# Optimization experiments

Measured on AMD Instinct MI355X. Metric: run time of the kernel, lower is better.

## Reference

```python
import math
import jax
import jax.numpy as jnp
from jax import lax

D_MODEL = 1024
BATCH = 8
SEQ = 4096
DEPTH = 2

MEM_LEN = 256
EPS = 1e-6
NEG_INF = -1e30
FORCE_SCORE = 1e4

POOL_WIDTH = D_MODEL // 2
POOL_WINDOWS = (2, 4, 8, 16)
POOL_GROUPS = len(POOL_WINDOWS)
POOL_GROUP_DIM = POOL_WIDTH // POOL_GROUPS
DN_WIDTH = D_MODEL - POOL_WIDTH
DN_HEAD_DIM = 128
DN_HEADS = DN_WIDTH // DN_HEAD_DIM
DN_CONV = 4
DN_CHUNK = 64
A_SIZES = (POOL_WIDTH, DN_WIDTH, DN_WIDTH, DN_WIDTH, DN_WIDTH, DN_HEADS, DN_HEADS)
IN_A_COLS = POOL_WIDTH + 4 * DN_WIDTH + 2 * DN_HEADS

NSA_HEAD_DIM = 64
NSA_HEADS = D_MODEL // NSA_HEAD_DIM
NSA_GROUPS = 4
NSA_REP = NSA_HEADS // NSA_GROUPS
NSA_KV = NSA_GROUPS * NSA_HEAD_DIM
CMP_LEN = 32
CMP_STRIDE = 16
CMP_HIDDEN = 2 * NSA_HEAD_DIM
SLC_LEN = 64
SLC_TOP = 16
WINDOW = 512
NSA_QBLOCK = 32
C_SIZES = (D_MODEL, NSA_KV, NSA_KV, NSA_KV, NSA_KV, NSA_KV, NSA_KV, 3 * NSA_HEADS)
IN_C_COLS = D_MODEL + 6 * NSA_KV + 3 * NSA_HEADS

XA_HEADS = 4
XA_HEAD_DIM = D_MODEL // XA_HEADS
FF_DIM = 4 * D_MODEL

N_EVEN = (DEPTH + 1) // 2
N_ODD = DEPTH // 2


def rmsnorm(x, g):
    xf = x.astype(jnp.float32)
    y = xf * lax.rsqrt(jnp.mean(xf * xf, axis=-1, keepdims=True) + EPS)
    return (y * g.astype(jnp.float32)).astype(x.dtype)


def l2norm(x):
    return x * lax.rsqrt(jnp.sum(x * x, axis=-1, keepdims=True) + EPS)


def alibi_slopes(n_heads):
    h = jnp.arange(1, n_heads + 1, dtype=jnp.float32)
    return jnp.exp2(-8.0 * h / n_heads)


def split_cols(z, sizes):
    outs, start = [], 0
    for n in sizes:
        outs.append(z[..., start:start + n])
        start += n
    return outs


def causal_depthwise_conv(x, w):
    width, ch = w.shape
    return lax.conv_general_dilated(
        x, w[:, None, :].astype(x.dtype), window_strides=(1,), padding=[(width - 1, 0)],
        dimension_numbers=('NWC', 'WIO', 'NWC'), feature_group_count=ch)


def multiscale_pool(u, pool_w, pool_scale):
    b, s, _ = u.shape
    uf = u.astype(jnp.float32)
    pos1 = jnp.arange(1, s + 1, dtype=jnp.float32)[None, :, None]
    outs = []
    for gi, win in enumerate(POOL_WINDOWS):
        ug = uf[..., gi * POOL_GROUP_DIM:(gi + 1) * POOL_GROUP_DIM]
        csum = jnp.pad(jnp.cumsum(ug, axis=1), ((0, 0), (1, 0), (0, 0)))
        lower = jnp.pad(csum, ((0, 0), (win - 1, 0), (0, 0)))[:, :s]
        mean = (csum[:, 1:] - lower) / jnp.minimum(pos1, float(win))
        outs.append(mean - ug)
    y = jnp.stack(outs, axis=2)
    y = jnp.einsum('bsgc,gcd->bsgd', y, pool_w.astype(jnp.float32)).reshape(b, s, POOL_WIDTH)
    return (y * pool_scale.astype(jnp.float32)).astype(u.dtype)


def gated_delta_rule(q, k, v, beta, log_decay):
    b, h, s, dk = q.shape
    dv = v.shape[-1]
    c = DN_CHUNK
    n = s // c
    q = q * (dk ** -0.5)
    q, k, v = (a.reshape(b, h, n, c, a.shape[-1]) for a in (q, k, v))
    beta = beta.reshape(b, h, n, c)
    gc = jnp.cumsum(log_decay.reshape(b, h, n, c), axis=-1)
    causal = jnp.tril(jnp.ones((c, c), dtype=bool))
    strict = jnp.tril(jnp.ones((c, c), dtype=bool), -1)
    diff = gc[..., :, None] - gc[..., None, :]
    decay_mat = jnp.where(causal, jnp.exp(jnp.where(causal, diff, 0.0)), 0.0)
    kb = k * beta[..., None]
    a_low = jnp.where(strict, jnp.einsum('bhnid,bhnjd->bhnij', kb, k) * decay_mat, 0.0)
    eye = jnp.eye(c, dtype=jnp.float32)
    t_mat = lax.linalg.triangular_solve(eye + a_low, jnp.broadcast_to(eye, a_low.shape),
                                        left_side=True, lower=True, unit_diagonal=True)
    w_c = jnp.matmul(t_mat, kb * jnp.exp(gc)[..., None])
    u_c = jnp.matmul(t_mat, v * beta[..., None])
    attn = jnp.where(causal, jnp.einsum('bhnid,bhnjd->bhnij', q, k) * decay_mat, 0.0)

    def step(state, xs):
        q_i, k_i, w_i, u_i, attn_i, gc_i = xs
        v_new = u_i - jnp.matmul(w_i, state)
        o_i = jnp.matmul(q_i * jnp.exp(gc_i)[..., None], state) + jnp.matmul(attn_i, v_new)
        g_last = gc_i[..., -1]
        k_dec = k_i * jnp.exp(g_last[..., None] - gc_i)[..., None]
        state = state * jnp.exp(g_last)[..., None, None] + jnp.einsum('bhcd,bhce->bhde', k_dec, v_new)
        return state, o_i

    xs = tuple(jnp.moveaxis(a, 2, 0) for a in (q, k, w_c, u_c, attn, gc))
    state0 = jnp.zeros((b, h, dk, dv), jnp.float32)
    _, o = lax.scan(step, state0, xs)
    return jnp.moveaxis(o, 0, 2).reshape(b, h, s, dv)


def gated_deltanet(q, k, v, gate, beta_logit, alpha_logit, conv_w, a_log, dt_bias, o_norm):
    b, s, _ = q.shape
    f32 = jnp.float32
    qkv = jax.nn.silu(causal_depthwise_conv(jnp.concatenate([q, k, v], axis=-1), conv_w))
    qkv = jnp.transpose(qkv.astype(f32).reshape(b, s, 3, DN_HEADS, DN_HEAD_DIM), (2, 0, 3, 1, 4))
    qh, kh, vh = l2norm(qkv[0]), l2norm(qkv[1]), qkv[2]
    beta = jnp.transpose(jax.nn.sigmoid(beta_logit.astype(f32)), (0, 2, 1))
    log_decay = -jnp.exp(a_log.astype(f32)) * jax.nn.softplus(alpha_logit.astype(f32) + dt_bias.astype(f32))
    o = gated_delta_rule(qh, kh, vh, beta, jnp.transpose(log_decay, (0, 2, 1)))
    o = jnp.transpose(o, (0, 2, 1, 3))
    o = rmsnorm(o, o_norm) * jax.nn.silu(gate.astype(f32).reshape(b, s, DN_HEADS, DN_HEAD_DIM))
    return o.reshape(b, s, DN_WIDTH).astype(q.dtype)


def pool_delta_mixer(h, w_in, pool_w, pool_scale, conv_w, a_log, dt_bias, o_norm, w_out):
    z = h @ w_in
    u, q, k, v, gate, beta_l, alpha_l = split_cols(z, A_SIZES)
    y_pool = multiscale_pool(u, pool_w, pool_scale)
    y_dn = gated_deltanet(q, k, v, gate, beta_l, alpha_l, conv_w, a_log, dt_bias, o_norm)
    return jnp.concatenate([y_pool, y_dn], axis=-1) @ w_out


def compress_kv(kv, pe, w1, w2):
    b, s, g, d = kv.shape
    n_str = s // CMP_STRIDE
    per = CMP_LEN // CMP_STRIDE
    n_cmp = n_str - per + 1
    c = kv.reshape(b, n_str, CMP_STRIDE, g, d)
    blocks = jnp.concatenate([c[:, j:j + n_cmp] for j in range(per)], axis=2)
    blocks = blocks + pe[None, None, :, None, :].astype(kv.dtype)
    flat = jnp.transpose(blocks, (0, 1, 3, 2, 4)).reshape(b, n_cmp, g, CMP_LEN * d)
    return jax.nn.silu(flat @ w1) @ w2


def nsa_attention(q, kc, vc, ks, vs, kw, vw, gate_logit, pe_k, w1_k, w2_k, pe_v, w1_v, w2_v):
    b, s, _ = q.shape
    dt = q.dtype
    f32 = jnp.float32
    g_, r_, d_ = NSA_GROUPS, NSA_REP, NSA_HEAD_DIM
    qh = q.reshape(b, s, g_, r_, d_)
    ck = compress_kv(kc.reshape(b, s, g_, d_), pe_k, w1_k, w2_k)
    cv = compress_kv(vc.reshape(b, s, g_, d_), pe_v, w1_v, w2_v)
    n_cmp = ck.shape[1]
    n_slc = s // SLC_LEN
    top_n = min(SLC_TOP, n_slc)
    ks_b = jnp.transpose(ks.reshape(b, n_slc, SLC_LEN, g_, d_), (0, 3, 1, 2, 4))
    vs_b = jnp.transpose(vs.reshape(b, n_slc, SLC_LEN, g_, d_), (0, 3, 1, 2, 4))
    kw_p = jnp.pad(kw.reshape(b, s, g_, d_), ((0, 0), (WINDOW, 0), (0, 0), (0, 0)))
    vw_p = jnp.pad(vw.reshape(b, s, g_, d_), ((0, 0), (WINDOW, 0), (0, 0), (0, 0)))
    gates = jax.nn.sigmoid(gate_logit.astype(f32)).reshape(b, s, g_, r_, 3)
    slopes = alibi_slopes(NSA_HEADS).reshape(g_, r_)
    scale = d_ ** -0.5
    c_lo = jnp.arange(n_cmp) * CMP_STRIDE
    cmp_end = c_lo + CMP_LEN - 1
    s_lo = jnp.arange(n_slc) * SLC_LEN
    overlap = jnp.clip(jnp.minimum(c_lo[:, None] + CMP_LEN, s_lo[None, :] + SLC_LEN)
                       - jnp.maximum(c_lo[:, None], s_lo[None, :]), 0, None).astype(f32) / CMP_LEN
    blk = jnp.arange(n_slc)
    in_blk = jnp.arange(SLC_LEN)
    win_off = jnp.arange(WINDOW + NSA_QBLOCK)
    b_idx = jnp.arange(b)[:, None, None, None]
    g_idx = jnp.arange(g_)[None, :, None, None]

    def one_block(i):
        q0 = i * NSA_QBLOCK
        qb = lax.dynamic_slice_in_dim(qh, q0, NSA_QBLOCK, axis=1)
        t = q0 + jnp.arange(NSA_QBLOCK)
        dist_c = (t[:, None] - cmp_end[None, :]).astype(f32)
        ok_c = dist_c >= 0
        sc = jnp.einsum('bqgrd,bcgd->bgrqc', qb, ck).astype(f32) * scale
        sc = jnp.where(ok_c, sc - slopes[:, :, None, None] * dist_c, NEG_INF)
        p_cmp = jnp.where(jnp.any(ok_c, axis=-1)[:, None], jax.nn.softmax(sc, axis=-1), 0.0)
        o_cmp = jnp.einsum('bgrqc,bcgd->bqgrd', p_cmp.astype(dt), cv)
        imp = jnp.einsum('bgrqc,cn->bgqn', p_cmp, overlap)
        cur = t[:, None] // SLC_LEN
        forced = (blk[None, :] == 0) | (blk[None, :] == cur) | (blk[None, :] == cur - 1)
        causal_blk = blk[None, :] * SLC_LEN <= t[:, None]
        imp = jnp.where(forced, FORCE_SCORE, jnp.where(causal_blk, imp, -1.0))
        _, idx = lax.top_k(imp, top_n)
        kg = ks_b[b_idx, g_idx, idx]
        vg = vs_b[b_idx, g_idx, idx]
        dist_s = (t[None, None, :, None, None] - (idx[..., None] * SLC_LEN + in_blk)).astype(f32)
        ss = jnp.einsum('bqgrd,bgqnld->bgrqnl', qb, kg).astype(f32) * scale
        ss = jnp.where(dist_s[:, :, None] >= 0,
                       ss - slopes[None, :, :, None, None, None] * dist_s[:, :, None], NEG_INF)
        p_slc = jax.nn.softmax(ss.reshape(b, g_, r_, NSA_QBLOCK, -1), axis=-1).reshape(ss.shape)
        o_slc = jnp.einsum('bgrqnl,bgqnld->bqgrd', p_slc.astype(dt), vg)
        kwb = lax.dynamic_slice_in_dim(kw_p, q0, WINDOW + NSA_QBLOCK, axis=1)
        vwb = lax.dynamic_slice_in_dim(vw_p, q0, WINDOW + NSA_QBLOCK, axis=1)
        kpos = q0 - WINDOW + win_off
        dist_w = t[:, None] - kpos[None, :]
        ok_w = (dist_w >= 0) & (dist_w < WINDOW) & (kpos[None, :] >= 0)
        sw = jnp.einsum('bqgrd,bkgd->bgrqk', qb, kwb).astype(f32) * scale
        sw = jnp.where(ok_w, sw - slopes[:, :, None, None] * dist_w.astype(f32), NEG_INF)
        p_win = jax.nn.softmax(sw, axis=-1)
        o_win = jnp.einsum('bgrqk,bkgd->bqgrd', p_win.astype(dt), vwb)
        gb = lax.dynamic_slice_in_dim(gates, q0, NSA_QBLOCK, axis=1)
        o = gb[..., 0:1] * o_cmp + gb[..., 1:2] * o_slc + gb[..., 2:3] * o_win
        return o.reshape(b, NSA_QBLOCK, NSA_HEADS * d_).astype(dt)

    out = lax.map(one_block, jnp.arange(s // NSA_QBLOCK))
    return jnp.moveaxis(out, 0, 1).reshape(b, s, NSA_HEADS * d_)
# ... rest of the reference not shown
```

## Files before the change

kernel.hip:

```cpp
#include <hip/hip_runtime.h>
#include <hip/hip_cooperative_groups.h>
#include <cstdio>
#include <cstdint>
namespace cg = cooperative_groups;
namespace pg8 {
#define PG8_LAS __attribute__((address_space(3)))
typedef unsigned short bf16_t;
typedef short bf16x8 __attribute__((ext_vector_type(8)));
typedef float f32x4 __attribute__((ext_vector_type(4)));
typedef unsigned u32x4 __attribute__((ext_vector_type(4)));
constexpr int BM = 256, BK = 64, HALF = 128, HTB = HALF * BK * 2  , STAGE_BYTES = 8 * HTB, NXCD = 8, WGM = 8;

__host__ __device__ __forceinline__ int lds_byte(int r, int c) { const int st = (r >> 4) * 2 + (c >> 5), rr = r & 15, cc = c & 31, ob = rr * 64 + cc * 2; return st * 1024 + (ob ^ (((ob >> 9) & 1) << 5)); }
__host__ __device__ __forceinline__ void stage_rc(int b, int& R, int& C) { const int st = b / 1024, sb = b % 1024, swz = sb ^ (((sb >> 9) & 1) << 5); R = (st >> 1) * 16 + swz / 64; C = (st & 1) * 32 + (swz % 64) / 2; }
__host__ __device__ __forceinline__ int perm32(int rho) { const int n = rho >> 4, i = rho & 15; return 8 * (i >> 2) + 4 * n + (i & 3); }

struct Unit { int pm, pn, ui; };
struct Gemm { const bf16_t* A; const bf16_t* Bt; int M, N, K; };

struct StaticOrder {
    int nM, nN, nwg, G, c;
    __host__ __device__ void init(int M, int N, int G_, int c_) { nM = M / BM; nN = N / BM; nwg = nM * nN; G = G_; c = c_; }
    __host__ __device__ bool next(int i, Unit& u) const {
        const long L = (long)i * G + c; if (L >= nwg) return false;
        int wgid = (int)L; { const int q = nwg / NXCD, r = nwg % NXCD, xcd = wgid % NXCD, off = wgid / NXCD; wgid = (xcd < r ? xcd * (q + 1) : r * (q + 1) + (xcd - r) * q) + off; }
        const int nig = WGM * nN, gid = wgid / nig, fm = gid * WGM, gsz = (nM - fm) < WGM ? (nM - fm) : WGM;
        u.pm = fm + ((wgid % nig) % gsz); u.pn = (wgid % nig) / gsz; u.ui = i; return true;
    }
    __device__ __forceinline__ void a_ready(const Unit&) const {}
    __device__ __forceinline__ void done(const Unit&) const {}
};
__device__ __forceinline__ unsigned cvt_pk_bf16(float lo, float hi) { unsigned r; asm volatile("v_cvt_pk_bf16_f32 %0, %1, %2" : "=v"(r) : "v"(lo), "v"(hi)); return r; }
typedef float f32x2 __attribute__((ext_vector_type(2)));
typedef float f32x2 __attribute__((ext_vector_type(2)));
template <class Epi, class Sched, bool ALIGN_EPI = false, bool SP2 = false>
__device__ __forceinline__ void gemm_phase(PG8_LAS unsigned char* lds, const Gemm g, const Sched& S, const Epi& E) {
    int tid_l = threadIdx.x; asm volatile("" : "+v"(tid_l));
    const int tid = tid_l, wid = __builtin_amdgcn_readfirstlane(tid >> 6), lane = tid & 63, wr = wid >> 2, wc = wid & 3, fr = lane & 15, fq = lane >> 4;
    const int K = g.K, nt = K / BK;
    unsigned voffA[2], voffB[2];
#pragma unroll
    for (int i = 0; i < 2; ++i) { int R, C; stage_rc(tid * 16 + i * 8192, R, C); const int Rb = Epi::PERM ? ((R & ~31) + perm32(R & 31)) : R;
        voffA[i] = (unsigned)(R * K + C) * 2u; voffB[i] = (unsigned)(Rb * K + C) * 2u; }
    const size_t kstep = (size_t)(BK * 2);
    const size_t hstep = (size_t)HALF * K * 2;
    const size_t tstep = 2 * hstep;
    const unsigned ldsw = (unsigned)wid * 1024u;
    const int aoff = lds_byte(wr * 64 + fr, fq * 8), boff = lds_byte(wc * 32 + fr, fq * 8);
#define PG8_SA(b, h) (((b) * 2 + (h)) * HTB)
#define PG8_SB(b, h) ((4 + (b) * 2 + (h)) * HTB)
#define PG8_STAGE(bufoff, gbase, voff) do { _Pragma("unroll") for (int _i = 0; _i < 2; ++_i) \
        __builtin_amdgcn_global_load_lds((const unsigned*)((const char*)(gbase) + (voff)[_i]), (PG8_LAS unsigned*)(lds + (bufoff) + ldsw + _i * 8192), 16, 0, 0); } while (0)
#define PG8_LDA(dst, b, h) do { _Pragma("unroll") for (int m = 0; m < 4; ++m) _Pragma("unroll") for (int k = 0; k < 2; ++k) dst[m][k] = *(const PG8_LAS bf16x8*)(lds + PG8_SA(b, h) + aoff + m * 2048 + k * 1024); } while (0)
#define PG8_LDB(dst, b, h) do { _Pragma("unroll") for (int n = 0; n < 2; ++n) _Pragma("unroll") for (int k = 0; k < 2; ++k) dst[n][k] = *(const PG8_LAS bf16x8*)(lds + PG8_SB(b, h) + boff + n * 2048 + k * 1024); } while (0)
#define PG8_MMA(ai, bj, At, Bt) do { __builtin_amdgcn_s_setprio(1); _Pragma("unroll") for (int m = 0; m < 4; ++m) _Pragma("unroll") for (int n = 0; n < 2; ++n) _Pragma("unroll") for (int k = 0; k < 2; ++k) \
        acc[ai][bj][m][n] = __builtin_amdgcn_mfma_f32_16x16x32_bf16(Bt[n][k], At[m][k], acc[ai][bj][m][n], 0, 0, 0); __builtin_amdgcn_s_setprio(0); } while (0)
#define PG8_WAIT_V(n) asm volatile("s_waitcnt vmcnt(" #n ")" ::: "memory")
#define PG8_WAIT_L(n) asm volatile("s_waitcnt lgkmcnt(" #n ")" ::: "memory")
#define PG8_BAR __builtin_amdgcn_s_barrier()
#define PG8_SCHED __builtin_amdgcn_sched_barrier(0)
    Unit cur, nxt; int ui = 0;
    if (!S.next(0, cur)) return;
    f32x4 acc[2][2][4][2];
#pragma unroll
    for (int a = 0; a < 2; ++a)
#pragma unroll
        for (int b = 0; b < 2; ++b)
#pragma unroll
            for (int m = 0; m < 4; ++m)
#pragma unroll
                for (int n = 0; n < 2; ++n) acc[a][b][m][n] = (f32x4){0.f, 0.f, 0.f, 0.f};
    bf16x8 At[4][2], B0[2][2], B1[2][2];
    const char* cA = (const char*)g.A + (size_t)cur.pm * tstep; const char* cB = (const char*)g.Bt + (size_t)cur.pn * tstep;
    S.a_ready(cur);
    if constexpr (SP2) {
        PG8_STAGE(PG8_SB(0, 0), cB, voffB); PG8_STAGE(PG8_SB(0, 1), cB + hstep, voffB); PG8_STAGE(PG8_SA(0, 0), cA, voffA); PG8_STAGE(PG8_SA(0, 1), cA + hstep, voffA);
        if (wr == 1) PG8_BAR;
        PG8_WAIT_V(2); PG8_BAR;
        PG8_STAGE(PG8_SB(1, 0), cB + kstep, voffB); PG8_STAGE(PG8_SA(1, 0), cA + kstep, voffA); PG8_STAGE(PG8_SB(1, 1), cB + hstep + kstep, voffB);
        PG8_WAIT_V(6); PG8_BAR;
    } else {
        PG8_STAGE(PG8_SB(0, 0), cB, voffB); PG8_STAGE(PG8_SA(0, 0), cA, voffA); PG8_STAGE(PG8_SB(0, 1), cB + hstep, voffB); PG8_STAGE(PG8_SA(0, 1), cA + hstep, voffA);
        if (wr == 1) PG8_BAR;
        PG8_WAIT_V(4); PG8_BAR;
        PG8_STAGE(PG8_SB(1, 0), cB + kstep, voffB); PG8_STAGE(PG8_SA(1, 0), cA + kstep, voffA); PG8_STAGE(PG8_SB(1, 1), cB + hstep + kstep, voffB);
        PG8_WAIT_V(6); PG8_BAR;
    }
    for (;;) {
        const bool has_next = S.next(ui + 1, nxt);
        const char* nA = has_next ? (const char*)g.A + (size_t)nxt.pm * tstep : cA; const char* nB = has_next ? (const char*)g.Bt + (size_t)nxt.pn * tstep : cB;
        for (int t = 0; t < nt; t += 2) {
            const bool last = (t == nt - 2);
            const char* a1 = cA + (size_t)(t + 1) * kstep;
            const char* a2 = last ? nA : cA + (size_t)(t + 2) * kstep; const char* b2 = last ? nB : cB + (size_t)(t + 2) * kstep;
            const char* a3 = a2 + kstep; const char* b3 = b2 + kstep;
            if (last && has_next) S.a_ready(nxt);
            if constexpr (SP2) {
            PG8_LDB(B0, 0, 0); PG8_LDB(B1, 0, 1); PG8_SCHED; PG8_LDA(At, 0, 0); PG8_STAGE(PG8_SA(1, 1), a1 + hstep, voffA);
            PG8_WAIT_V(8); PG8_WAIT_L(0); PG8_BAR; PG8_MMA(0, 0, At, B0); PG8_MMA(0, 1, At, B1); PG8_BAR; PG8_SCHED;
            PG8_LDA(At, 0, 1); PG8_STAGE(PG8_SB(0, 0), b2, voffB); PG8_STAGE(PG8_SB(0, 1), b2 + hstep, voffB); PG8_STAGE(PG8_SA(0, 0), a2, voffA);
            PG8_WAIT_V(8); PG8_WAIT_L(0); PG8_BAR; PG8_MMA(1, 0, At, B0); PG8_MMA(1, 1, At, B1); PG8_BAR; PG8_SCHED;
            PG8_LDB(B0, 1, 0); PG8_LDB(B1, 1, 1); PG8_SCHED; PG8_LDA(At, 1, 0); PG8_STAGE(PG8_SA(0, 1), a2 + hstep, voffA);
            PG8_WAIT_V(8); PG8_WAIT_L(0); PG8_BAR; PG8_MMA(0, 0, At, B0); PG8_MMA(0, 1, At, B1); PG8_BAR; PG8_SCHED;
            PG8_LDA(At, 1, 1); PG8_STAGE(PG8_SB(1, 0), b3, voffB); PG8_STAGE(PG8_SB(1, 1), b3 + hstep, voffB); PG8_STAGE(PG8_SA(1, 0), a3, voffA);
            PG8_WAIT_V(8); PG8_WAIT_L(0); PG8_BAR; PG8_MMA(1, 0, At, B0); PG8_MMA(1, 1, At, B1); PG8_BAR; PG8_SCHED;
            } else {
            PG8_LDB(B0, 0, 0); PG8_SCHED; PG8_LDA(At, 0, 0); PG8_STAGE(PG8_SA(1, 1), a1 + hstep, voffA);
            PG8_WAIT_L(8); PG8_BAR; PG8_WAIT_L(0); PG8_MMA(0, 0, At, B0); PG8_BAR; PG8_SCHED;
            PG8_LDB(B1, 0, 1); PG8_STAGE(PG8_SB(0, 0), b2, voffB);
            PG8_BAR; PG8_WAIT_L(0); PG8_MMA(0, 1, At, B1); PG8_BAR;
            PG8_LDA(At, 0, 1); PG8_STAGE(PG8_SA(0, 0), a2, voffA);
            PG8_BAR; PG8_WAIT_L(0); PG8_MMA(1, 0, At, B0); PG8_BAR; PG8_SCHED;
            PG8_STAGE(PG8_SB(0, 1), b2 + hstep, voffB);
            PG8_WAIT_V(6); PG8_BAR; PG8_MMA(1, 1, At, B1); PG8_BAR;
            PG8_LDB(B0, 1, 0); PG8_SCHED; PG8_LDA(At, 1, 0); PG8_STAGE(PG8_SA(0, 1), a2 + hstep, voffA);
            PG8_WAIT_L(8); PG8_BAR; PG8_WAIT_L(0); PG8_MMA(0, 0, At, B0); PG8_BAR; PG8_SCHED;
            PG8_LDB(B1, 1, 1); PG8_STAGE(PG8_SB(1, 0), b3, voffB);
            PG8_BAR; PG8_WAIT_L(0); PG8_MMA(0, 1, At, B1); PG8_BAR;
            PG8_LDA(At, 1, 1); PG8_STAGE(PG8_SA(1, 0), a3, voffA);
            PG8_BAR; PG8_WAIT_L(0); PG8_MMA(1, 0, At, B0); PG8_BAR; PG8_SCHED;
            PG8_STAGE(PG8_SB(1, 1), b3 + hstep, voffB);
            PG8_WAIT_V(6); PG8_BAR; PG8_MMA(1, 1, At, B1); PG8_BAR;
            }
        }
        if constexpr (ALIGN_EPI) { if (wr == 0) PG8_BAR; }
        if constexpr (!Epi::AFTER_DRAIN) { E(acc, cur, wr, wc, fr, fq); S.done(cur); }
        if (!has_next) break;
#pragma unroll
        for (int a = 0; a < 2; ++a)
#pragma unroll
            for (int b = 0; b < 2; ++b)
#pragma unroll
                for (int m = 0; m < 4; ++m)
#pragma unroll
                    for (int n = 0; n < 2; ++n) acc[a][b][m][n] = (f32x4){0.f, 0.f, 0.f, 0.f};
        cur = nxt; cA = nA; cB = nB; ++ui;
        if constexpr (ALIGN_EPI) { if (wr == 1) PG8_BAR; }
    }
    PG8_WAIT_V(0);
    if constexpr (!ALIGN_EPI) { if (wr == 0) PG8_BAR; }
    PG8_BAR;
    if constexpr (Epi::AFTER_DRAIN) { E.fused(acc, cur, wr, wc, fr, fq, lds, wid, lane); S.done(cur); }
#undef PG8_SA
#undef PG8_SB
#undef PG8_STAGE
#undef PG8_LDA
#undef PG8_LDB
#undef PG8_MMA
#undef PG8_WAIT_V
#undef PG8_WAIT_L
#undef PG8_BAR
#undef PG8_SCHED
}
}
namespace pg8 {
__device__ __forceinline__ float row_rstd(const float* ss, int row) {
    const f32x4* p = (const f32x4*)(ss + (size_t)row * 16);
    const f32x4 a = p[0], b = p[1], c = p[2], d = p[3];
    const float s = (((a[0] + a[1]) + (a[2] + a[3])) + ((b[0] + b[1]) + (b[2] + b[3]))) + (((c[0] + c[1]) + (c[2] + c[3])) + ((d[0] + d[1]) + (d[2] + d[3])));
    return rsqrtf(s * (1.0f / 1024.0f) + 1e-6f);
}
__device__ __forceinline__ u32x4 pack8(f32x4 v0, f32x4 v1) { u32x4 w; w.x = cvt_pk_bf16(v0[0], v0[1]); w.y = cvt_pk_bf16(v0[2], v0[3]); w.z = cvt_pk_bf16(v1[0], v1[1]); w.w = cvt_pk_bf16(v1[2], v1[3]); return w; }

template <int ACT  > struct EpiBf {
    static constexpr bool PERM = true, AFTER_DRAIN = false;
    bf16_t* O; int ldc; const PG8_LAS float* rs; float mul;
    __device__ __forceinline__ void operator()(const f32x4 (&acc)[2][2][4][2], const Unit& u, int wr, int wc, int fr, int fq) const {
        const int row0 = u.pm * BM + wr * 64 + fr, col0 = u.pn * BM + wc * 32 + 8 * fq;
#pragma unroll
        for (int ai = 0; ai < 2; ++ai)
#pragma unroll
            for (int m = 0; m < 4; ++m) { const int row = row0 + ai * HALF + m * 16; const float sc = rs ? mul * rs[256 * u.ui + ai * HALF + wr * 64 + m * 16 + fr] : mul; bf16_t* rowp = O + (size_t)row * ldc + col0;
#pragma unroll
                for (int bj = 0; bj < 2; ++bj) { f32x4 v0 = acc[ai][bj][m][0] * sc, v1 = acc[ai][bj][m][1] * sc;
                    if (ACT == 1) {
#pragma unroll
                        for (int j = 0; j < 4; ++j) { const float a = fmaxf(v0[j], 0.f), b = fmaxf(v1[j], 0.f); v0[j] = a * a; v1[j] = b * b; } }
                    *(u32x4*)(rowp + bj * HALF) = pack8(v0, v1); } }
    }
};
struct EpiF32 {
    static constexpr bool PERM = true, AFTER_DRAIN = false;
    float* C; int ldc;
    __device__ __forceinline__ void operator()(const f32x4 (&acc)[2][2][4][2], const Unit& u, int wr, int wc, int fr, int fq) const {
        const int row0 = u.pm * BM + wr * 64 + fr, col0 = u.pn * BM + wc * 32 + 8 * fq;
#pragma unroll
        for (int ai = 0; ai < 2; ++ai)
#pragma unroll
// ... 36 lines not shown
    static constexpr bool PERM = true, AFTER_DRAIN = false;
    bf16_t* z; float* ba; const PG8_LAS float* rs;
    __device__ __forceinline__ void operator()(const f32x4 (&acc)[2][2][4][2], const Unit& u, int wr, int wc, int fr, int fq) const {
        const int row0 = u.pm * BM + wr * 64 + fr, col0 = u.pn * BM + wc * 32 + 8 * fq;
#pragma unroll
        for (int ai = 0; ai < 2; ++ai)
#pragma unroll
            for (int m = 0; m < 4; ++m) { const int row = row0 + ai * HALF + m * 16; const float sc = rs[256 * u.ui + ai * HALF + wr * 64 + m * 16 + fr];
                if (u.pn < 10) { bf16_t* rowp = z + (size_t)row * 2560 + col0;
#pragma unroll
                    for (int bj = 0; bj < 2; ++bj) *(u32x4*)(rowp + bj * HALF) = pack8(acc[ai][bj][m][0] * sc, acc[ai][bj][m][1] * sc);
                } else if (wc == 0 && fq == 0) { *(f32x4*)(ba + (size_t)row * 8) = acc[ai][0][m][0] * sc; *(f32x4*)(ba + (size_t)row * 8 + 4) = acc[ai][0][m][1] * sc; } }
    }
};
struct EpiInC {
    static constexpr bool PERM = true, AFTER_DRAIN = false;
    bf16_t* q; bf16_t* kv; float* gates; const PG8_LAS float* rs;
    __device__ __forceinline__ void operator()(const f32x4 (&acc)[2][2][4][2], const Unit& u, int wr, int wc, int fr, int fq) const {
        const int row0 = u.pm * BM + wr * 64 + fr, col0 = u.pn * BM + wc * 32 + 8 * fq;
#pragma unroll
        for (int ai = 0; ai < 2; ++ai)
#pragma unroll
            for (int m = 0; m < 4; ++m) { const int row = row0 + ai * HALF + m * 16; const float sc = rs[256 * u.ui + ai * HALF + wr * 64 + m * 16 + fr];
                if (u.pn < 4) { bf16_t* rowp = q + (size_t)row * 1024 + col0;
#pragma unroll
                    for (int bj = 0; bj < 2; ++bj) *(u32x4*)(rowp + bj * HALF) = pack8(acc[ai][bj][m][0] * sc, acc[ai][bj][m][1] * sc);
                } else if (u.pn < 10) { const int b = row >> 12, s = row & 4095;
#pragma unroll
                    for (int bj = 0; bj < 2; ++bj) { const int cp = col0 + bj * HALF - 1024, kind = cp >> 8, g = (cp >> 6) & 3, d = cp & 63;
                        *(u32x4*)(kv + (size_t)kind * ((size_t)32768 * 256) + ((size_t)((b * 4 + g) * 4096 + s)) * 64 + d) = pack8(acc[ai][bj][m][0] * sc, acc[ai][bj][m][1] * sc); }
                } else { const int cl = wc * 32 + 8 * fq; if (cl < 48) { *(f32x4*)(gates + (size_t)row * 48 + cl) = acc[ai][0][m][0] * sc; *(f32x4*)(gates + (size_t)row * 48 + cl + 4) = acc[ai][0][m][1] * sc; } } }
    }
};
}
#define LAS __attribute__((address_space(3)))
typedef unsigned short bf16;
typedef float f32x4 __attribute__((ext_vector_type(4)));
typedef unsigned v4u __attribute__((ext_vector_type(4)));
typedef unsigned v2u __attribute__((ext_vector_type(2)));
typedef short bf16x8 __attribute__((ext_vector_type(8)));
typedef float f32x16 __attribute__((ext_vector_type(16)));
typedef short v4i16 __attribute__((ext_vector_type(4)));
typedef float f32x2_t __attribute__((ext_vector_type(2))); typedef __bf16 bf16x2_t __attribute__((ext_vector_type(2)));
__device__ __forceinline__ unsigned cvtpk(float lo, float hi) { f32x2_t v = {lo, hi}; bf16x2_t b = __builtin_convertvector(v, bf16x2_t); return __builtin_bit_cast(unsigned, b); }

constexpr int NWAVES = 8, NTHR = 512;
constexpr int T = 32768, SEQ = 4096, DM = 1024, FF = 4096;
constexpr int LDS_BYTES = 147456;
constexpr float EPS = 1e-6f;

enum { I_X = 0, I_MEM, I_A_LN, I_A_WIN, I_A_POOLW, I_A_POOLS, I_A_CONV, I_A_ALOG, I_A_DTB, I_A_ONORM, I_A_WOUT,
       I_C_LN, I_C_WIN, I_C_PEK, I_C_W1K, I_C_W2K, I_C_PEV, I_C_W1V, I_C_W2V, I_C_WOUT,
       I_XA_LN, I_XA_MLN, I_XA_WQ, I_XA_WK, I_XA_WV, I_XA_WO, I_FF_LN, I_FF_W1, I_FF_W2, I_FLN, N_IN };

constexpr size_t MiB = (size_t)1 << 20;
constexpr size_t WS_AIN = 0, WS_AOUT = 6 * MiB, WS_CIN = 8 * MiB, WS_COUT = 14 * MiB, WS_XQ = 16 * MiB, WS_XKV = 20 * MiB, WS_XO = 28 * MiB;
constexpr size_t WS_F1 = 32 * MiB, WS_F2 = 48 * MiB, WS_CMPK = 64 * MiB, WS_CMPV = 64 * MiB + 512 * 1024, WS_CBIAS = 65 * MiB;
constexpr size_t WS_MEMH = 66 * MiB, WS_MEMKV = 74 * MiB, WS_SS = 90 * MiB, WS_BA = 92 * MiB, WS_GATES = 93 * MiB, WS_CK = 99 * MiB, WS_CV = 100 * MiB;
constexpr size_t WS_P01K = 101 * MiB, WS_P01V = 109 * MiB, WS_POOLW = 117 * MiB;
constexpr size_t WS_Z = 120 * MiB, WS_Y = 280 * MiB, WS_QXA = 344 * MiB, WS_XH = 408 * MiB, WS_HMID = 120 * MiB, WS_END = 489 * MiB;
constexpr size_t KV_KIND = (size_t)T * 256;

struct Params { const float* in[N_IN]; float* out; unsigned char* ws; int ph_lo, ph_hi; };

__device__ __forceinline__ float bf2f(unsigned v) { return __uint_as_float(v << 16); }
__device__ __forceinline__ unsigned f2bf(float f) { unsigned u = __float_as_uint(f); return (u + 0x7fffu + ((u >> 16) & 1u)) >> 16; }
// ... 2 lines not shown
#pragma unroll
    for (int o = 1; o < 64; o <<= 1) v += __shfl_xor(v, o);
    return v;
}
__device__ __forceinline__ float wave_max(float v) {
#pragma unroll
    for (int o = 1; o < 64; o <<= 1) v = fmaxf(v, __shfl_xor(v, o));
    return v;
}
__device__ __forceinline__ float silu_f(float x) { return x / (1.f + __expf(-x)); }
__device__ __forceinline__ float sigmoid_f(float x) { return 1.f / (1.f + __expf(-x)); }
#define LDS_WAIT() asm volatile("s_waitcnt lgkmcnt(0)" ::: "memory")

__device__ __forceinline__ void transpose_item(const float* W, int K, int N, int ld, const float* gain, bf16* WT, int row_off, LAS float* scr, int item, int lane) {
    const int nblk = N / 32, kb = item / nblk, nb = item % nblk, k0 = 64 * kb, n0 = 32 * nb;
#pragma unroll
    for (int i = 0; i < 8; ++i) { const int kk = 8 * i + (lane >> 3), nn = (lane & 7) * 4; f32x4 v = *(const f32x4*)(W + (size_t)(k0 + kk) * ld + n0 + nn); if (gain) v = v * gain[k0 + kk];
        scr[kk * 33 + nn] = v.x; scr[kk * 33 + nn + 1] = v.y; scr[kk * 33 + nn + 2] = v.z; scr[kk * 33 + nn + 3] = v.w; }
    LDS_WAIT();
    const int c = lane & 7;
#pragma unroll
    for (int j = 0; j < 4; ++j) { const int n = (lane >> 3) + 8 * j; const LAS float* s = scr + (8 * c) * 33 + n;
        v4u o; o.x = pk2(s[0 * 33], s[1 * 33]); o.y = pk2(s[2 * 33], s[3 * 33]); o.z = pk2(s[4 * 33], s[5 * 33]); o.w = pk2(s[6 * 33], s[7 * 33]);
        *(v4u*)(WT + (size_t)(row_off + n0 + n) * K + k0 + 8 * c) = o; }
    LDS_WAIT();
}
#define TJOB(W_, K_, N_, LD_, G_, WT_, RO_) { const int ni_ = ((K_) / 64) * ((N_) / 32); if (r < ni_) { transpose_item((W_), (K_), (N_), (LD_), (G_), (WT_), (RO_), scr, r, lane); continue; } r -= ni_; }

__device__ __forceinline__ void phase_prologue(const Params& P, LAS unsigned char* lds) {
    int tid_l = threadIdx.x; asm volatile("" : "+v"(tid_l)); const int tid = tid_l, lane = tid & 63, wave = tid >> 6;
    const int gw = blockIdx.x * NWAVES + wave, NGW = gridDim.x * NWAVES;
    unsigned char* ws = P.ws;
    LAS float* scr = (LAS float*)(lds + wave * 16384);
    constexpr int NITEMS = 1280 + 512 + 1280 + 512 + 2 * 512 + 4 * 512 + 2 * 512 + 2 * 2048 + 2 * 2048 + 4 * 64;
    for (int it = gw; it < NITEMS; it += NGW) {
        int r = it;
        TJOB(P.in[I_A_WIN], 1024, 2560, 2568, P.in[I_A_LN], (bf16*)(ws + WS_AIN), 0)
        TJOB(P.in[I_A_WOUT], 1024, 1024, 1024, nullptr, (bf16*)(ws + WS_AOUT), 0)
        TJOB(P.in[I_C_WIN], 1024, 2560, 2608, P.in[I_C_LN], (bf16*)(ws + WS_CIN), 0)
        TJOB(P.in[I_C_WOUT], 1024, 1024, 1024, nullptr, (bf16*)(ws + WS_COUT), 0)
        TJOB(P.in[I_XA_WQ], 1024, 1024, 1024, P.in[I_XA_LN], (bf16*)(ws + WS_XQ), 0)
        TJOB(P.in[I_XA_WQ] + 1048576, 1024, 1024, 1024, P.in[I_XA_LN] + 1024, (bf16*)(ws + WS_XQ) + 1048576, 0)
        TJOB(P.in[I_XA_WK], 1024, 1024, 1024, P.in[I_XA_MLN], (bf16*)(ws + WS_XKV), 0)
        TJOB(P.in[I_XA_WV], 1024, 1024, 1024, P.in[I_XA_MLN], (bf16*)(ws + WS_XKV), 1024)
        TJOB(P.in[I_XA_WK] + 1048576, 1024, 1024, 1024, P.in[I_XA_MLN] + 1024, (bf16*)(ws + WS_XKV) + 2097152, 0)
        TJOB(P.in[I_XA_WV] + 1048576, 1024, 1024, 1024, P.in[I_XA_MLN] + 1024, (bf16*)(ws + WS_XKV) + 2097152, 1024)
        TJOB(P.in[I_XA_WO], 1024, 1024, 1024, nullptr, (bf16*)(ws + WS_XO), 0)
        TJOB(P.in[I_XA_WO] + 1048576, 1024, 1024, 1024, nullptr, (bf16*)(ws + WS_XO) + 1048576, 0)
        TJOB(P.in[I_FF_W1], 1024, 4096, 4096, P.in[I_FF_LN], (bf16*)(ws + WS_F1), 0)
        TJOB(P.in[I_FF_W1] + 4194304, 1024, 4096, 4096, P.in[I_FF_LN] + 1024, (bf16*)(ws + WS_F1) + 4194304, 0)
        TJOB(P.in[I_FF_W2], 4096, 1024, 1024, nullptr, (bf16*)(ws + WS_F2), 0)
        TJOB(P.in[I_FF_W2] + 4194304, 4096, 1024, 1024, nullptr, (bf16*)(ws + WS_F2) + 4194304, 0)
        TJOB(P.in[I_C_W1K], 1024, 128, 128, nullptr, (bf16*)(ws + WS_CMPK), 0)
        TJOB(P.in[I_C_W1K] + 131072, 1024, 128, 128, nullptr, (bf16*)(ws + WS_CMPK), 128)
        TJOB(P.in[I_C_W1V], 1024, 128, 128, nullptr, (bf16*)(ws + WS_CMPV), 0)
        TJOB(P.in[I_C_W1V] + 131072, 1024, 128, 128, nullptr, (bf16*)(ws + WS_CMPV), 128)
    }
    const int gt = blockIdx.x * NTHR + tid, NGT = gridDim.x * NTHR;
    for (int i = gt; i < 256 * 1024; i += NGT) { const int k = i >> 8, j = i & 255;
        { float v = 0.f; if (j < 8) v = P.in[I_A_LN][k] * P.in[I_A_WIN][(size_t)k * 2568 + 2560 + j]; ((bf16*)(ws + WS_AIN))[(size_t)(2560 + j) * 1024 + k] = (bf16)f2bf(v); }
        { float v = 0.f; if (j < 48) v = P.in[I_C_LN][k] * P.in[I_C_WIN][(size_t)k * 2608 + 2560 + j]; ((bf16*)(ws + WS_CIN))[(size_t)(2560 + j) * 1024 + k] = (bf16)f2bf(v); } }
    for (int i = gt; i < 4 * 128 * 128; i += NGT) { const int g = i >> 14, d = (i >> 7) & 127, c = i & 127; ((bf16*)(ws + WS_POOLW))[i] = (bf16)f2bf(P.in[I_A_POOLW][(size_t)g * 16384 + c * 128 + d] * P.in[I_A_POOLS][g * 128 + d]); }
    if (gw < 256) { const int n = gw & 127; const float* pe = gw < 128 ? P.in[I_C_PEK] : P.in[I_C_PEV]; const float* w1 = gw < 128 ? P.in[I_C_W1K] : P.in[I_C_W1V];
        float s = 0.f;
#pragma unroll 8
        for (int j = 0; j < 32; ++j) { const int i = lane + 64 * j; s += pe[i] * w1[(size_t)i * 128 + n]; }
        s = wave_sum(s); if (lane == 0) ((float*)(ws + WS_CBIAS))[gw] = s; }
    { bf16* xh = (bf16*)(ws + WS_XH); float* ss = (float*)(ws + WS_SS);
      for (int m = gw; m < T; m += NGW) { const f32x4* xr = (const f32x4*)(P.in[I_X] + (size_t)m * DM) + lane; f32x4 v[4]; float s = 0.f;
#pragma unroll
          for (int j = 0; j < 4; ++j) { v[j] = xr[64 * j]; s += (v[j].x * v[j].x + v[j].y * v[j].y) + (v[j].z * v[j].z + v[j].w * v[j].w); }
          s = wave_sum(s);
          v2u* o8 = (v2u*)(xh + (size_t)m * DM) + lane;
#pragma unroll
          for (int j = 0; j < 4; ++j) { v2u w; w.x = pk2(v[j].x, v[j].y); w.y = pk2(v[j].z, v[j].w); o8[64 * j] = w; }
          if (lane < 16) ss[(size_t)m * 16 + lane] = lane == 0 ? s : 0.f; } }
    { bf16* mh = (bf16*)(ws + WS_MEMH);
      for (int m = gw; m < 2048; m += NGW) { const f32x4* xr = (const f32x4*)(P.in[I_MEM] + (size_t)m * DM) + lane; f32x4 v[4]; float s = 0.f;
#pragma unroll
          for (int j = 0; j < 4; ++j) { v[j] = xr[64 * j]; s += (v[j].x * v[j].x + v[j].y * v[j].y) + (v[j].z * v[j].z + v[j].w * v[j].w); }
          const float rs = rsqrtf(wave_sum(s) * (1.f / DM) + EPS);
          v2u* o8 = (v2u*)(mh + (size_t)m * DM) + lane;
#pragma unroll
          for (int j = 0; j < 4; ++j) { v2u w; w.x = pk2(v[j].x * rs, v[j].y * rs); w.y = pk2(v[j].z * rs, v[j].w * rs); o8[64 * j] = w; } } }
}

__device__ __forceinline__ void phase_final(const Params& P) {
    const int tid = threadIdx.x, lane = tid & 63, wave = tid >> 6;
    const int gw = blockIdx.x * NWAVES + wave, NGW = gridDim.x * NWAVES;
    const float* ss = (const float*)(P.ws + WS_SS); const bf16* xh = (const bf16*)(P.ws + WS_XH);
    for (int m = gw; m < T; m += NGW) { f32x4* orow = (f32x4*)(P.out + (size_t)m * DM); const f32x4* gr = (const f32x4*)P.in[I_FLN];
        const float rs = pg8::row_rstd(ss, m);
#pragma unroll
        for (int j = 0; j < 2; ++j) { const v4u p = *(const v4u*)(xh + (size_t)m * DM + (j * 64 + lane) * 8); const f32x4 g0 = gr[(j * 64 + lane) * 2], g1 = gr[(j * 64 + lane) * 2 + 1];
            orow[(j * 64 + lane) * 2] = (f32x4){bf2f(p.x & 0xffff) * rs * g0.x, bf2f(p.x >> 16) * rs * g0.y, bf2f(p.y & 0xffff) * rs * g0.z, bf2f(p.y >> 16) * rs * g0.w};
            orow[(j * 64 + lane) * 2 + 1] = (f32x4){bf2f(p.z & 0xffff) * rs * g1.x, bf2f(p.z >> 16) * rs * g1.y, bf2f(p.w & 0xffff) * rs * g1.z, bf2f(p.w >> 16) * rs * g1.w}; } }
}
__device__ __forceinline__ void phase_pool(const Params& P, LAS unsigned char* lds) {
    int tid_l = threadIdx.x; asm volatile("" : "+v"(tid_l)); const int tid = tid_l, lane = tid & 63, wave = tid >> 6; const int g = blockIdx.x & 3, win = 2 << g;
    const bf16* z = (const bf16*)(P.ws + WS_Z); bf16* y = (bf16*)(P.ws + WS_Y);
    LAS unsigned short* ur = (LAS unsigned short*)lds;
    LAS unsigned char* yp = lds + 20480;
    const int nt = wave & 3, mt = wave >> 2, q = lane & 31, h = lane >> 5;
    bf16x8 bfr[8];
    { const bf16* bt = (const bf16*)(P.ws + WS_POOLW) + (size_t)g * 16384 + (size_t)(nt * 32 + q) * 128 + 8 * h;
#pragma unroll
      for (int ks = 0; ks < 8; ++ks) bfr[ks] = *(const bf16x8*)(bt + 16 * ks); }
    v4u pre[3];
#define POOL_LOAD(it_) { const int t0_ = ((it_) >> 2) * 64, s0_ = t0_ & (SEQ - 1); _Pragma("unroll") for (int j = 0; j < 3; ++j) { const int p = tid + 512 * j, row = p >> 4, pc = p & 15; pre[j] = (v4u){0u, 0u, 0u, 0u}; \
        if (p < 79 * 16 && s0_ + row - 15 >= 0) pre[j] = *(const v4u*)(z + (size_t)(t0_ + row - 15) * 2560 + g * 128 + pc * 8); } }
    int it = blockIdx.x; if (it < 2048) POOL_LOAD(it)
    for (; it < 2048; it += gridDim.x) { const int t0 = (it >> 2) * 64, s0 = t0 & (SEQ - 1);
#pragma unroll
        for (int j = 0; j < 3; ++j) { const int p = tid + 512 * j; if (p < 79 * 16) *(LAS v4u*)(lds + (p >> 4) * 256 + (p & 15) * 16) = pre[j]; }
        __syncthreads();
        if (it + (int)gridDim.x < 2048) POOL_LOAD(it + (int)gridDim.x)
        { const int c = tid & 127, tq = tid >> 7; float sum = 0.f;
          for (int j = 1; j < win; ++j) sum += bf2f(ur[(tq * 16 + 15 - j) * 128 + c]);
#pragma unroll 4
// ... 745 lines not shown
            const unsigned og = xb_add(&bar[XB_TOP], 1u);
            const unsigned tg = og / nx;
            if (og + 1u == (tg + 1u) * nx) xb_add(&bar[XB_TOPGEN], 1u);
            else XB_SPIN(xb_ld(&bar[XB_TOPGEN]) == tg, bar);
            __builtin_amdgcn_fence(__ATOMIC_ACQUIRE, "agent");
            xb_add(&bar[XB_XGEN(b.x)], 1u);
            asm volatile("s_waitcnt vmcnt(0)" ::: "memory");
        } else {
            XB_SPIN(xb_ld(&bar[XB_XGEN(b.x)]) == gen, bar);
            __builtin_amdgcn_fence(__ATOMIC_ACQUIRE, "agent");
            asm volatile("s_waitcnt vmcnt(0)" ::: "memory");
        }
    }
    __syncthreads();
}

constexpr int LDS_RS_OFF = 131072;
template <class E> __device__ __forceinline__ void run_gemm(LAS unsigned char* lds, const bf16* A, const bf16* Bt, int M, int N, int K, const E& e, const float* ss = nullptr) {
    pg8::Gemm g{A, Bt, M, N, K}; pg8::StaticOrder So; So.init(M, N, (int)gridDim.x, (int)blockIdx.x);
    if (ss) { pg8::Unit u; LAS float* rs = (LAS float*)(lds + LDS_RS_OFF);
        for (int i = 0; So.next(i, u); ++i) { const int r = threadIdx.x; if (r < 256) rs[256 * i + r] = pg8::row_rstd(ss, u.pm * 256 + r); }
        __syncthreads(); }
    pg8::gemm_phase<E, pg8::StaticOrder, true, true>(lds, g, So, e);
}
constexpr int N_PHASES = 22;
#ifndef MK_PER_PHASE
#define MK_PER_PHASE 0
#endif

template <int ph> __device__ __forceinline__ void do_phase(const Params& P, LAS unsigned char* lds) {
    unsigned char* ws = P.ws;
    bf16* xh = (bf16*)(ws + WS_XH); float* ss = (float*)(ws + WS_SS); bf16* yb = (bf16*)(ws + WS_Y); bf16* zb = (bf16*)(ws + WS_Z);
    if constexpr (ph == 0) phase_prologue(P, lds);
    else if constexpr (ph == 1) { pg8::EpiInA e{zb, (float*)(ws + WS_BA), (LAS float*)(lds + LDS_RS_OFF)}; run_gemm(lds, xh, (const bf16*)(ws + WS_AIN), T, 2816, 1024, e, ss);
        { pg8::EpiBf<0> e2{(bf16*)(ws + WS_MEMKV), 4096, nullptr, 1.f}; run_gemm(lds, (const bf16*)(ws + WS_MEMH), (const bf16*)(ws + WS_XKV), 2048, 4096, 1024, e2); } }
    else if constexpr (ph == 2) phase_dna(P, lds);
    else if constexpr (ph == 3) phase_dnb(P, lds);
    else if constexpr (ph == 4) phase_dnc(P, lds);
    else if constexpr (ph == 11) { pg8::EpiInC e{zb, zb + (size_t)T * 1024, (float*)(ws + WS_GATES), (LAS float*)(lds + LDS_RS_OFF)}; run_gemm(lds, xh, (const bf16*)(ws + WS_CIN), T, 2816, 1024, e, ss); }
    else if constexpr (ph == 12) { const int kvs = (int)blockIdx.x >> 5;
        if (kvs < 2) { pg8::EpiF32 e{(float*)(ws + (kvs ? WS_P01V : WS_P01K)), 256};
            pg8::Gemm g{zb + (size_t)T * 1024 + (size_t)kvs * KV_KIND, (const bf16*)(ws + (kvs ? WS_CMPV : WS_CMPK)), 8192, 256, 1024}; pg8::StaticOrder So; So.init(8192, 256, (int)gridDim.x, (int)blockIdx.x & 31);
            pg8::gemm_phase<pg8::EpiF32, pg8::StaticOrder, true, true>(lds, g, So, e);
            pg8::Unit u; So.next(0, u);
            __builtin_amdgcn_fence(__ATOMIC_RELEASE, "agent"); asm volatile("s_waitcnt vmcnt(0)" ::: "memory"); __syncthreads(); __builtin_amdgcn_fence(__ATOMIC_ACQUIRE, "agent"); asm volatile("s_waitcnt vmcnt(0)" ::: "memory");
            cmpfin_bg(P, lds, kvs, u.pm); } }
    else if constexpr (ph == 13) { }
    else if constexpr (ph == 14) phase_nsa(P, lds);
    else if constexpr (ph == 21) phase_final(P);
    else { constexpr int l = ph >= 15 ? 1 : 0, k = ph - (l ? 15 : 5);
        if constexpr (k == 1) {
            { pg8::EpiBf<0> e{(bf16*)(ws + WS_QXA), 1024, (LAS float*)(lds + LDS_RS_OFF), 1.f}; run_gemm(lds, xh, (const bf16*)(ws + WS_XQ) + (size_t)l * 1048576, T, 1024, 1024, e, ss); } }
        else if constexpr (k == 2) phase_xatt(P, lds, l);
        else if constexpr (k == 4) { pg8::EpiBf<1> e{(bf16*)(ws + WS_HMID), 4096, (LAS float*)(lds + LDS_RS_OFF), 1.f}; run_gemm(lds, xh, (const bf16*)(ws + WS_F1) + (size_t)l * 4194304, T, 4096, 1024, e, ss); }
        else { const bf16* A = k == 5 ? (const bf16*)(ws + WS_HMID) : yb; constexpr int K = k == 5 ? 4096 : 1024;
            const bf16* Bt = k == 0 ? (const bf16*)(ws + (l ? WS_COUT : WS_AOUT)) : k == 3 ? (const bf16*)(ws + WS_XO) + (size_t)l * 1048576 : (const bf16*)(ws + WS_F2) + (size_t)l * 4194304;
            if constexpr (ph == 5) { pg8::EpiRes<true> e{xh, ss, P.in[I_X]}; run_gemm(lds, A, Bt, T, 1024, K, e); }
            else { pg8::EpiRes<false> e{xh, ss, nullptr}; run_gemm(lds, A, Bt, T, 1024, K, e); } } }
}
__global__ void __launch_bounds__(NTHR, 2) trunk_fwd(Params P) {
    extern __shared__ __attribute__((aligned(16))) unsigned char lds_raw[];
    LAS unsigned char* lds = (LAS unsigned char*)lds_raw;
    cg::grid_group grid = cg::this_grid();
    const int lo = P.ph_lo, hi = P.ph_hi;
#ifndef PROBE_PH
#define PROBE_PH -1
#endif
    if (threadIdx.x < 2) ((LAS unsigned*)(lds + LDS_CTL_OFF))[threadIdx.x] = 0u;
    __syncthreads();
    const XcdBarrier bar = xcd_barrier_post((unsigned*)(P.ws + WS_CTL), (volatile LAS unsigned*)(lds + LDS_CTL_OFF));
    if (P.ph_lo < 0) grid.sync();
#define SEAM(k) { xcd_barrier(bar); }
#define RUN(k) if (lo <= (k) && (k) < hi) { if ((k) == PROBE_PH) { do_phase<(k)>(P, lds); SEAM(k) } do_phase<(k)>(P, lds); if ((k) + 1 < hi) SEAM(k) }
    RUN(0) RUN(1) RUN(2) RUN(3) RUN(4) RUN(5) RUN(6) RUN(7) RUN(8) RUN(9) RUN(10) RUN(11) RUN(12) RUN(14) RUN(15) RUN(16) RUN(17) RUN(18) RUN(19) RUN(20) RUN(21)
#undef RUN
}

extern "C" void kernel_launch(void* const* d_in, const int* in_sizes, int n_in, void* d_out, int out_size, void* d_ws, size_t ws_size, hipStream_t stream) {
    static int grid = 0;
// ... 24 lines not shown
```

Before: 2.947 ms.

## Merge phase-1 GEMMs into one dual tile schedule and defer layer-1 weight conversion

Phase 1 now runs the layer-0 input projection and the memory K/V projection as one combined persistent GEMM. A dual tile order hands out tiles from both problems and picks the pointers and epilogue per tile, which removes the tail of the first GEMM before the second starts. The layer-1 weight conversions (NSA output, cross-attn Q/O, FFN W1/W2) move out of the prologue into phase 12. There they run on the blocks that sit idle during the compression GEMM. The risk is extra per-tile branching, and phase 12 assumes more than 64 blocks exist.

```diff
diff --git a/kernel.hip b/kernel.hip
--- a/kernel.hip
+++ b/kernel.hip
@@ -15,8 +15,8 @@
 __host__ __device__ __forceinline__ void stage_rc(int b, int& R, int& C) { const int st = b / 1024, sb = b % 1024, swz = sb ^ (((sb >> 9) & 1) << 5); R = (st >> 1) * 16 + swz / 64; C = (st & 1) * 32 + (swz % 64) / 2; }
 __host__ __device__ __forceinline__ int perm32(int rho) { const int n = rho >> 4, i = rho & 15; return 8 * (i >> 2) + 4 * n + (i & 3); }
 
-struct Unit { int pm, pn, ui; };
-struct Gemm { const bf16_t* A; const bf16_t* Bt; int M, N, K; };
+struct Unit { int pm, pn, ui, kind; };
+struct Gemm { const bf16_t* A; const bf16_t* Bt; int M, N, K; const bf16_t* A2 = nullptr; const bf16_t* Bt2 = nullptr; };
 
 struct StaticOrder {
     int nM, nN, nwg, G, c;
@@ -25,7 +25,7 @@
         const long L = (long)i * G + c; if (L >= nwg) return false;
         int wgid = (int)L; { const int q = nwg / NXCD, r = nwg % NXCD, xcd = wgid % NXCD, off = wgid / NXCD; wgid = (xcd < r ? xcd * (q + 1) : r * (q + 1) + (xcd - r) * q) + off; }
         const int nig = WGM * nN, gid = wgid / nig, fm = gid * WGM, gsz = (nM - fm) < WGM ? (nM - fm) : WGM;
-        u.pm = fm + ((wgid % nig) % gsz); u.pn = (wgid % nig) / gsz; u.ui = i; return true;
+        u.pm = fm + ((wgid % nig) % gsz); u.pn = (wgid % nig) / gsz; u.ui = i; u.kind = 0; return true;
     }
     __device__ __forceinline__ void a_ready(const Unit&) const {}
     __device__ __forceinline__ void done(const Unit&) const {}
@@ -71,7 +71,7 @@
 #pragma unroll
                 for (int n = 0; n < 2; ++n) acc[a][b][m][n] = (f32x4){0.f, 0.f, 0.f, 0.f};
     bf16x8 At[4][2], B0[2][2], B1[2][2];
-    const char* cA = (const char*)g.A + (size_t)cur.pm * tstep; const char* cB = (const char*)g.Bt + (size_t)cur.pn * tstep;
+    const char* cA = (const char*)(cur.kind ? g.A2 : g.A) + (size_t)cur.pm * tstep; const char* cB = (const char*)(cur.kind ? g.Bt2 : g.Bt) + (size_t)cur.pn * tstep;
     S.a_ready(cur);
     if constexpr (SP2) {
         PG8_STAGE(PG8_SB(0, 0), cB, voffB); PG8_STAGE(PG8_SB(0, 1), cB + hstep, voffB); PG8_STAGE(PG8_SA(0, 0), cA, voffA); PG8_STAGE(PG8_SA(0, 1), cA + hstep, voffA);
@@ -88,7 +88,7 @@
     }
     for (;;) {
         const bool has_next = S.next(ui + 1, nxt);
-        const char* nA = has_next ? (const char*)g.A + (size_t)nxt.pm * tstep : cA; const char* nB = has_next ? (const char*)g.Bt + (size_t)nxt.pn * tstep : cB;
+        const char* nA = has_next ? (const char*)(nxt.kind ? g.A2 : g.A) + (size_t)nxt.pm * tstep : cA; const char* nB = has_next ? (const char*)(nxt.kind ? g.Bt2 : g.Bt) + (size_t)nxt.pn * tstep : cB;
         for (int t = 0; t < nt; t += 2) {
             const bool last = (t == nt - 2);
             const char* a1 = cA + (size_t)(t + 1) * kstep;
@@ -154,6 +154,17 @@
 }
 }
 namespace pg8 {
+struct DualOrder {
+    StaticOrder s1, s2; int G, c;
+    __host__ __device__ void init(int M1, int N1, int M2, int N2, int G_, int c_) { s1.init(M1, N1, 1, 0); s2.init(M2, N2, 1, 0); G = G_; c = c_; }
+    __host__ __device__ bool next(int i, Unit& u) const {
+        const long L = (long)i * G + c; if (L >= s1.nwg + s2.nwg) return false;
+        if (L < s1.nwg) { s1.next((int)L, u); u.kind = 0; } else { s2.next((int)(L - s1.nwg), u); u.kind = 1; }
+        u.ui = i; return true;
+    }
+    __device__ __forceinline__ void a_ready(const Unit&) const {}
+    __device__ __forceinline__ void done(const Unit&) const {}
+};
 __device__ __forceinline__ float row_rstd(const float* ss, int row) {
     const f32x4* p = (const f32x4*)(ss + (size_t)row * 16);
     const f32x4 a = p[0], b = p[1], c = p[2], d = p[3];
@@ -256,6 +267,11 @@
                 } else { const int cl = wc * 32 + 8 * fq; if (cl < 48) { *(f32x4*)(gates + (size_t)row * 48 + cl) = acc[ai][0][m][0] * sc; *(f32x4*)(gates + (size_t)row * 48 + cl + 4) = acc[ai][0][m][1] * sc; } } }
     }
 };
+template <class E0, class E1> struct EpiDual {
+    static constexpr bool PERM = true, AFTER_DRAIN = false;
+    E0 e0; E1 e1;
+    __device__ __forceinline__ void operator()(const f32x4 (&acc)[2][2][4][2], const Unit& u, int wr, int wc, int fr, int fq) const { if (u.kind) e1(acc, u, wr, wc, fr, fq); else e0(acc, u, wr, wc, fr, fq); }
+};
 }
 #define LAS __attribute__((address_space(3)))
 typedef unsigned short bf16;
@@ -324,25 +340,20 @@
     const int gw = blockIdx.x * NWAVES + wave, NGW = gridDim.x * NWAVES;
     unsigned char* ws = P.ws;
     LAS float* scr = (LAS float*)(lds + wave * 16384);
-    constexpr int NITEMS = 1280 + 512 + 1280 + 512 + 2 * 512 + 4 * 512 + 2 * 512 + 2 * 2048 + 2 * 2048 + 4 * 64;
+    constexpr int NITEMS = 1280 + 512 + 1280 + 512 + 4 * 512 + 512 + 2048 + 2048 + 4 * 64;
     for (int it = gw; it < NITEMS; it += NGW) {
         int r = it;
         TJOB(P.in[I_A_WIN], 1024, 2560, 2568, P.in[I_A_LN], (bf16*)(ws + WS_AIN), 0)
         TJOB(P.in[I_A_WOUT], 1024, 1024, 1024, nullptr, (bf16*)(ws + WS_AOUT), 0)
         TJOB(P.in[I_C_WIN], 1024, 2560, 2608, P.in[I_C_LN], (bf16*)(ws + WS_CIN), 0)
-        TJOB(P.in[I_C_WOUT], 1024, 1024, 1024, nullptr, (bf16*)(ws + WS_COUT), 0)
         TJOB(P.in[I_XA_WQ], 1024, 1024, 1024, P.in[I_XA_LN], (bf16*)(ws + WS_XQ), 0)
-        TJOB(P.in[I_XA_WQ] + 1048576, 1024, 1024, 1024, P.in[I_XA_LN] + 1024, (bf16*)(ws + WS_XQ) + 1048576, 0)
         TJOB(P.in[I_XA_WK], 1024, 1024, 1024, P.in[I_XA_MLN], (bf16*)(ws + WS_XKV), 0)
         TJOB(P.in[I_XA_WV], 1024, 1024, 1024, P.in[I_XA_MLN], (bf16*)(ws + WS_XKV), 1024)
         TJOB(P.in[I_XA_WK] + 1048576, 1024, 1024, 1024, P.in[I_XA_MLN] + 1024, (bf16*)(ws + WS_XKV) + 2097152, 0)
         TJOB(P.in[I_XA_WV] + 1048576, 1024, 1024, 1024, P.in[I_XA_MLN] + 1024, (bf16*)(ws + WS_XKV) + 2097152, 1024)
         TJOB(P.in[I_XA_WO], 1024, 1024, 1024, nullptr, (bf16*)(ws + WS_XO), 0)
-        TJOB(P.in[I_XA_WO] + 1048576, 1024, 1024, 1024, nullptr, (bf16*)(ws + WS_XO) + 1048576, 0)
         TJOB(P.in[I_FF_W1], 1024, 4096, 4096, P.in[I_FF_LN], (bf16*)(ws + WS_F1), 0)
-        TJOB(P.in[I_FF_W1] + 4194304, 1024, 4096, 4096, P.in[I_FF_LN] + 1024, (bf16*)(ws + WS_F1) + 4194304, 0)
         TJOB(P.in[I_FF_W2], 4096, 1024, 1024, nullptr, (bf16*)(ws + WS_F2), 0)
-        TJOB(P.in[I_FF_W2] + 4194304, 4096, 1024, 1024, nullptr, (bf16*)(ws + WS_F2) + 4194304, 0)
         TJOB(P.in[I_C_W1K], 1024, 128, 128, nullptr, (bf16*)(ws + WS_CMPK), 0)
         TJOB(P.in[I_C_W1K] + 131072, 1024, 128, 128, nullptr, (bf16*)(ws + WS_CMPK), 128)
         TJOB(P.in[I_C_W1V], 1024, 128, 128, nullptr, (bf16*)(ws + WS_CMPV), 0)
@@ -377,6 +388,19 @@
           for (int j = 0; j < 4; ++j) { v2u w; w.x = pk2(v[j].x * rs, v[j].y * rs); w.y = pk2(v[j].z * rs, v[j].w * rs); o8[64 * j] = w; } } }
 }
 
+__device__ __forceinline__ void phase_conv_late(const Params& P, LAS unsigned char* lds, int gw, int NGW) {
+    const int tid = threadIdx.x, lane = tid & 63, wave = tid >> 6; unsigned char* ws = P.ws;
+    LAS float* scr = (LAS float*)(lds + wave * 16384);
+    constexpr int NITEMS = 512 + 512 + 512 + 2048 + 2048;
+    for (int it = gw; it < NITEMS; it += NGW) {
+        int r = it;
+        TJOB(P.in[I_C_WOUT], 1024, 1024, 1024, nullptr, (bf16*)(ws + WS_COUT), 0)
+        TJOB(P.in[I_XA_WQ] + 1048576, 1024, 1024, 1024, P.in[I_XA_LN] + 1024, (bf16*)(ws + WS_XQ) + 1048576, 0)
+        TJOB(P.in[I_XA_WO] + 1048576, 1024, 1024, 1024, nullptr, (bf16*)(ws + WS_XO) + 1048576, 0)
+        TJOB(P.in[I_FF_W1] + 4194304, 1024, 4096, 4096, P.in[I_FF_LN] + 1024, (bf16*)(ws + WS_F1) + 4194304, 0)
+        TJOB(P.in[I_FF_W2] + 4194304, 4096, 1024, 1024, nullptr, (bf16*)(ws + WS_F2) + 4194304, 0)
+    }
+}
 __device__ __forceinline__ void phase_final(const Params& P) {
     const int tid = threadIdx.x, lane = tid & 63, wave = tid >> 6;
     const int gw = blockIdx.x * NWAVES + wave, NGW = gridDim.x * NWAVES;
@@ -1188,8 +1212,14 @@
     unsigned char* ws = P.ws;
     bf16* xh = (bf16*)(ws + WS_XH); float* ss = (float*)(ws + WS_SS); bf16* yb = (bf16*)(ws + WS_Y); bf16* zb = (bf16*)(ws + WS_Z);
     if constexpr (ph == 0) phase_prologue(P, lds);
-    else if constexpr (ph == 1) { pg8::EpiInA e{zb, (float*)(ws + WS_BA), (LAS float*)(lds + LDS_RS_OFF)}; run_gemm(lds, xh, (const bf16*)(ws + WS_AIN), T, 2816, 1024, e, ss);
-        { pg8::EpiBf<0> e2{(bf16*)(ws + WS_MEMKV), 4096, nullptr, 1.f}; run_gemm(lds, (const bf16*)(ws + WS_MEMH), (const bf16*)(ws + WS_XKV), 2048, 4096, 1024, e2); } }
+    else if constexpr (ph == 1) {
+        pg8::Gemm g{xh, (const bf16*)(ws + WS_AIN), T, 2816, 1024, (const bf16*)(ws + WS_MEMH), (const bf16*)(ws + WS_XKV)};
+        pg8::DualOrder So; So.init(T, 2816, 2048, 4096, (int)gridDim.x, (int)blockIdx.x);
+        { pg8::Unit u; LAS float* rs = (LAS float*)(lds + LDS_RS_OFF);
+          for (int i = 0; So.next(i, u); ++i) { const int r = threadIdx.x; if (r < 256 && u.kind == 0) rs[256 * i + r] = pg8::row_rstd(ss, u.pm * 256 + r); }
+          __syncthreads(); }
+        pg8::EpiDual<pg8::EpiInA, pg8::EpiBf<0>> e{{zb, (float*)(ws + WS_BA), (LAS float*)(lds + LDS_RS_OFF)}, {(bf16*)(ws + WS_MEMKV), 4096, nullptr, 1.f}};
+        pg8::gemm_phase<pg8::EpiDual<pg8::EpiInA, pg8::EpiBf<0>>, pg8::DualOrder, true, true>(lds, g, So, e); }
     else if constexpr (ph == 2) phase_dna(P, lds);
     else if constexpr (ph == 3) phase_dnb(P, lds);
     else if constexpr (ph == 4) phase_dnc(P, lds);
@@ -1200,7 +1230,8 @@
             pg8::gemm_phase<pg8::EpiF32, pg8::StaticOrder, true, true>(lds, g, So, e);
             pg8::Unit u; So.next(0, u);
             __builtin_amdgcn_fence(__ATOMIC_RELEASE, "agent"); asm volatile("s_waitcnt vmcnt(0)" ::: "memory"); __syncthreads(); __builtin_amdgcn_fence(__ATOMIC_ACQUIRE, "agent"); asm volatile("s_waitcnt vmcnt(0)" ::: "memory");
-            cmpfin_bg(P, lds, kvs, u.pm); } }
+            cmpfin_bg(P, lds, kvs, u.pm); }
+        else phase_conv_late(P, lds, ((int)blockIdx.x - 64) * NWAVES + (int)(threadIdx.x >> 6), ((int)gridDim.x - 64) * NWAVES); }
     else if constexpr (ph == 13) { }
     else if constexpr (ph == 14) phase_nsa(P, lds);
     else if constexpr (ph == 21) phase_final(P);
```

After: 2.919 ms. Within noise of the previous version (-0.9%).
